# Performance work log

Measured on AMD Instinct MI355X. Metric: run time of the kernel, lower is better.

## Reference

```python
import math
import jax
import jax.numpy as jnp
from jax import lax

D_MODEL = 1024
BATCH = 16
SEQ = 2048
DEPTH = 4

GRID_W = 64
CTX_LEN = 256
HEAD_DIM = 64
DN_HEADS = 4
DN_WIDTH = DN_HEADS * HEAD_DIM
DN_CHUNK = 64
CONV_W = 5
SWA_HEADS = 8
SWA_KV_HEADS = 2
SWA_GROUP = SWA_HEADS // SWA_KV_HEADS
SWA_WIDTH = SWA_HEADS * HEAD_DIM
SWA_KV_WIDTH = SWA_KV_HEADS * HEAD_DIM
WINDOW = 128
SWA_BLOCK = 128
ROPE_BASE = 10000.0
HG_HEADS = 4
HG_WIDTH = HG_HEADS * HEAD_DIM
HG_CHUNK = 64
D_MIX = DN_WIDTH + SWA_WIDTH + HG_WIDTH
D_FF = 4 * D_MODEL
N_MOD = 6
EPS = 1e-6
F32 = jnp.float32
IN_SIZES = (3 * DN_WIDTH, DN_WIDTH, 2 * DN_HEADS, 2 * DN_HEADS,
            SWA_WIDTH, SWA_KV_WIDTH, SWA_KV_WIDTH,
            HG_WIDTH, 2 * HG_WIDTH, HG_WIDTH, HG_WIDTH)
D_IN = 4 * DN_WIDTH + 4 * DN_HEADS + SWA_WIDTH + 2 * SWA_KV_WIDTH + 5 * HG_WIDTH


def rmsnorm(x, gain):
    xf = x.astype(F32)
    y = xf * lax.rsqrt(jnp.mean(xf * xf, axis=-1, keepdims=True) + EPS)
    return (y * gain.astype(F32)).astype(x.dtype)


def modulate(h, shift, scale):
    return h * (1 + scale) + shift


def to_heads(a, n):
    B, T, _ = a.shape
    return a.reshape(B, T, n, -1).transpose(0, 2, 1, 3)


def from_heads(a):
    B, H, T, d = a.shape
    return a.transpose(0, 2, 1, 3).reshape(B, T, H * d)


def l2norm(a):
    a = a.astype(F32)
    return a * lax.rsqrt(jnp.sum(a * a, axis=-1, keepdims=True) + EPS)


def head_norm_gate(o, gain, gate):
    o = o * lax.rsqrt(jnp.mean(o * o, axis=-1, keepdims=True) + EPS) * gain.astype(F32)
    return (from_heads(o) * jax.nn.silu(gate.astype(F32))).astype(gate.dtype)


def centred_conv(a, w):
    pad = CONV_W // 2
    return lax.conv_general_dilated(a, w[:, None, :], (1,), [(pad, pad)],
                                    dimension_numbers=('NWC', 'WIO', 'NWC'),
                                    feature_group_count=a.shape[-1])


def split_in(p):
    out, start = [], 0
    for size in IN_SIZES:
        out.append(p[..., start:start + size])
        start += size
    return out


def flip_t(a, d):
    return jnp.flip(a, axis=2) if d else a


def to_chunks(a, C):
    B, H, T = a.shape[:3]
    return jnp.moveaxis(a.reshape((B, H, T // C, C) + a.shape[3:]), 2, 0)


def from_chunks(a):
    a = jnp.moveaxis(a, 0, 2)
    return a.reshape(a.shape[:2] + (-1,) + a.shape[4:])


def axial_rope_tables(T):
    rows = T // GRID_W
    row = jnp.repeat(jnp.arange(rows), GRID_W).astype(F32)
    col = jnp.tile(jnp.arange(GRID_W), rows).astype(F32)
    half = HEAD_DIM // 2
    inv = ROPE_BASE ** (-jnp.arange(0, half, 2, dtype=F32) / half)
    ang = jnp.concatenate([row[:, None] * inv, col[:, None] * inv], axis=-1)
    return jnp.cos(ang), jnp.sin(ang)


def apply_rope(a, cos, sin):
    a1, a2 = a[..., :HEAD_DIM // 2], a[..., HEAD_DIM // 2:]
    return jnp.concatenate([a1 * cos - a2 * sin, a1 * sin + a2 * cos], axis=-1)


def gated_delta_scan(q, k, v, beta, g, S0):
    C = DN_CHUNK
    tri = jnp.tril(jnp.ones((C, C), bool))
    strict = jnp.tril(jnp.ones((C, C), bool), -1)
    eye = jnp.eye(C, dtype=F32)

    def step(S, blk):
        qi, ki, vi, bi, gi = blk
        gc = jnp.cumsum(gi, axis=-1)
        decay = jnp.exp(jnp.where(tri, gc[..., :, None] - gc[..., None, :], -jnp.inf))
        kb = ki * bi[..., None]
        a = jnp.where(strict, jnp.einsum('bhid,bhjd->bhij', kb, ki) * decay, 0.0) + eye
        rhs = jnp.concatenate([vi * bi[..., None], kb * jnp.exp(gc)[..., None]], axis=-1)
        uw = lax.linalg.triangular_solve(a, rhs, left_side=True, lower=True, unit_diagonal=True)
        u, w = uw[..., :HEAD_DIM], uw[..., HEAD_DIM:]
        v_new = u - jnp.einsum('bhck,bhkv->bhcv', w, S)
        scores = jnp.einsum('bhid,bhjd->bhij', qi, ki) * decay
        o = (jnp.einsum('bhck,bhkv->bhcv', qi * jnp.exp(gc)[..., None], S)
             + jnp.einsum('bhij,bhjv->bhiv', scores, v_new))
        g_last = gc[..., -1:]
        S = (S * jnp.exp(g_last)[..., None]
             + jnp.einsum('bhck,bhcv->bhkv', ki * jnp.exp(g_last - gc)[..., None], v_new))
        return S, o

    S, o = lax.scan(step, S0, tuple(to_chunks(t, C) for t in (q, k, v, beta, g)))
    return from_chunks(o), S


def gla_scan(q, k, v, logf, S0):
    C = HG_CHUNK
    tri = jnp.tril(jnp.ones((C, C), bool))[:, :, None]

    def step(S, blk):
        qi, ki, vi, lfi = blk
        bc = jnp.cumsum(lfi, axis=2)
        decay = jnp.exp(jnp.where(tri, bc[:, :, :, None, :] - bc[:, :, None, :, :], -jnp.inf))
        scores = jnp.einsum('bhik,bhijk,bhjk->bhij', qi, decay, ki)
        o = (jnp.einsum('bhij,bhjv->bhiv', scores, vi)
             + jnp.einsum('bhck,bhkv->bhcv', qi * jnp.exp(bc), S))
        b_last = bc[:, :, -1:, :]
        S = (S * jnp.exp(b_last)[:, :, 0, :, None]
             + jnp.einsum('bhck,bhcv->bhkv', ki * jnp.exp(b_last - bc), vi))
        return S, o

    S, o = lax.scan(step, S0, tuple(to_chunks(t, C) for t in (q, k, v, logf)))
    return from_chunks(o), S


def deltanet_group(p_lat, p_ctx, conv_w, A_log, dt_bias, norm_g, need_ctx):
    def prep(qkv, a, b):
        qkv = jax.nn.silu(centred_conv(qkv, conv_w))
        q, k, v = jnp.split(qkv, 3, axis=-1)
        q = l2norm(to_heads(q, DN_HEADS)) * HEAD_DIM ** -0.5
        k = l2norm(to_heads(k, DN_HEADS))
        v = to_heads(v, DN_HEADS).astype(F32)
        B, T, _ = a.shape
        a = a.reshape(B, T, 2, DN_HEADS).astype(F32)
        g = -jnp.exp(A_log.astype(F32)) * jax.nn.softplus(a + dt_bias.astype(F32))
        beta = jax.nn.sigmoid(b.reshape(B, T, 2, DN_HEADS).astype(F32))
        return q, k, v, g.transpose(2, 0, 3, 1), beta.transpose(2, 0, 3, 1)

    qkv_l, gate_l, a_l, b_l = p_lat
    qkv_c, gate_c, a_c, b_c = p_ctx
    ql, kl, vl, gl, bl = prep(qkv_l, a_l, b_l)
    qc, kc, vc, gc, bc = prep(qkv_c, a_c, b_c)
    B, H = ql.shape[:2]
    o_l = jnp.zeros_like(vl)
    o_c = jnp.zeros_like(vc)
    for d in range(2):
        S0 = jnp.zeros((B, H, HEAD_DIM, HEAD_DIM), F32)
        oc, S_ctx = gated_delta_scan(flip_t(qc, d), flip_t(kc, d), flip_t(vc, d),
                                     flip_t(bc[d], d), flip_t(gc[d], d), S0)
        ol, _ = gated_delta_scan(flip_t(ql, d), flip_t(kl, d), flip_t(vl, d),
                                 flip_t(bl[d], d), flip_t(gl[d], d), S_ctx)
        o_l = o_l + flip_t(ol, d)
        o_c = o_c + flip_t(oc, d)
    y_l = head_norm_gate(o_l, norm_g, gate_l)
    y_c = head_norm_gate(o_c, norm_g, gate_c) if need_ctx else None
    return y_l, y_c


def swa_group(q_l, k_l, v_l, q_c, k_c, v_c, sink, cos, sin, need_ctx):
    B, T, _ = q_l.shape
    L = k_c.shape[1]
    nb, Bk = T // SWA_BLOCK, SWA_BLOCK
    scale = HEAD_DIM ** -0.5
    ql = apply_rope(to_heads(q_l, SWA_HEADS).astype(F32), cos, sin) * scale
    kl = apply_rope(to_heads(k_l, SWA_KV_HEADS).astype(F32), cos, sin)
    vl = to_heads(v_l, SWA_KV_HEADS).astype(F32)
    kc = to_heads(k_c, SWA_KV_HEADS).astype(F32)
    vc = to_heads(v_c, SWA_KV_HEADS).astype(F32)
    sink = sink.astype(F32).reshape(SWA_KV_HEADS, SWA_GROUP)
    qb = ql.reshape(B, SWA_KV_HEADS, SWA_GROUP, nb, Bk, HEAD_DIM)

    def band(a):
        ap = jnp.pad(a, ((0, 0), (0, 0), (Bk, Bk), (0, 0))).reshape(B, SWA_KV_HEADS, nb + 2, Bk, HEAD_DIM)
        return jnp.concatenate([ap[:, :, :-2], ap[:, :, 1:-1], ap[:, :, 2:]], axis=3)

    kb, vb = band(kl), band(vl)
    blk = jnp.arange(nb)[:, None]
    qpos = blk * Bk + jnp.arange(Bk)[None, :]
    kpos = (blk - 1) * Bk + jnp.arange(3 * Bk)[None, :]
    valid = ((jnp.abs(qpos[:, :, None] - kpos[:, None, :]) <= WINDOW)
             & (kpos[:, None, :] >= 0) & (kpos[:, None, :] < T))
    s_loc = jnp.where(valid, jnp.einsum('bhgnqd,bhnkd->bhgnqk', qb, kb), -jnp.inf)
    s_ctx = jnp.einsum('bhgnqd,bhld->bhgnql', qb, kc)
    s_sink = jnp.broadcast_to(sink[None, :, :, None, None, None], s_loc.shape[:-1] + (1,))
    p = jax.nn.softmax(jnp.concatenate([s_loc, s_ctx, s_sink], axis=-1), axis=-1)
    o = (jnp.einsum('bhgnqk,bhnkd->bhgnqd', p[..., :3 * Bk], vb)
         + jnp.einsum('bhgnql,bhld->bhgnqd', p[..., 3 * Bk:3 * Bk + L], vc))
    y_l = from_heads(o.reshape(B, SWA_HEADS, T, HEAD_DIM)).astype(q_l.dtype)
    y_c = None
    if need_ctx:
        qc = (to_heads(q_c, SWA_HEADS).astype(F32) * scale).reshape(B, SWA_KV_HEADS, SWA_GROUP, L, HEAD_DIM)
        s_cc = jnp.einsum('bhgld,bhmd->bhglm', qc, kc)
        s_sk = jnp.broadcast_to(sink[None, :, :, None, None], s_cc.shape[:-1] + (1,))
        pc = jax.nn.softmax(jnp.concatenate([s_cc, s_sk], axis=-1), axis=-1)
        oc = jnp.einsum('bhglm,bhmd->bhgld', pc[..., :L], vc)
        y_c = from_heads(oc.reshape(B, SWA_HEADS, L, HEAD_DIM)).astype(q_c.dtype)
    return y_l, y_c


def hgrn2_group(p_lat, p_ctx, lb, norm_g, need_ctx):
    lbh = lb.astype(F32).reshape(2, HG_HEADS, HEAD_DIM)

    def prep(q, f, i):
        B, T, _ = f.shape
        z = f.reshape(B, T, 2, HG_HEADS, HEAD_DIM).astype(F32)
        logf = jnp.logaddexp(jnp.log(lbh), jnp.log1p(-lbh) + jax.nn.log_sigmoid(z))
        k = (1 - lbh) * jax.nn.sigmoid(-z)
        perm = (2, 0, 3, 1, 4)
        return (to_heads(q, HG_HEADS).astype(F32), to_heads(i, HG_HEADS).astype(F32),
                k.transpose(perm), logf.transpose(perm))

    q_l, f_l, i_l, gate_l = p_lat
    q_c, f_c, i_c, gate_c = p_ctx
    ql, vl, kl, lfl = prep(q_l, f_l, i_l)
    qc, vc, kc, lfc = prep(q_c, f_c, i_c)
    B = ql.shape[0]
    o_l = jnp.zeros_like(vl)
    o_c = jnp.zeros_like(vc)
    for d in range(2):
        S0 = jnp.zeros((B, HG_HEADS, HEAD_DIM, HEAD_DIM), F32)
        oc, S_ctx = gla_scan(flip_t(qc, d), flip_t(kc[d], d), flip_t(vc, d), flip_t(lfc[d], d), S0)
        ol, _ = gla_scan(flip_t(ql, d), flip_t(kl[d], d), flip_t(vl, d), flip_t(lfl[d], d), S_ctx)
        o_l = o_l + flip_t(ol, d)
        o_c = o_c + flip_t(oc, d)
    y_l = head_norm_gate(o_l, norm_g, gate_l)
# ... rest of the reference not shown
```

## Files before the change

### kernel.hip

```cpp
#include <hip/hip_runtime.h>
#include <hip/hip_cooperative_groups.h>
#include <cstdio>
#include <cstdint>
namespace cg = cooperative_groups;

__device__ __forceinline__ int lane_id_fresh() { unsigned m = ~0u; asm volatile("" : "+s"(m)); return (int)__builtin_amdgcn_mbcnt_hi(m, __builtin_amdgcn_mbcnt_lo(m, 0u)); }
namespace pg8 {
#define PG8_LAS __attribute__((address_space(3)))
typedef unsigned short bf16_t;
typedef short bf16x8 __attribute__((ext_vector_type(8)));
typedef float f32x4 __attribute__((ext_vector_type(4)));
typedef unsigned u32x4 __attribute__((ext_vector_type(4)));
constexpr int BM = 256, BK = 64, HALF = 128, HTB = HALF * BK * 2  , STAGE_BYTES = 8 * HTB, NXCD = 8, WGM = 8;

__host__ __device__ __forceinline__ int lds_byte(int r, int c) { const int st = (r >> 4) * 2 + (c >> 5), rr = r & 15, cc = c & 31, ob = rr * 64 + cc * 2; return st * 1024 + (ob ^ (((ob >> 9) & 1) << 5)); }
__host__ __device__ __forceinline__ void stage_rc(int b, int& R, int& C) { const int st = b / 1024, sb = b % 1024, swz = sb ^ (((sb >> 9) & 1) << 5); R = (st >> 1) * 16 + swz / 64; C = (st & 1) * 32 + (swz % 64) / 2; }
__host__ __device__ __forceinline__ int perm32(int rho) { const int n = rho >> 4, i = rho & 15; return 8 * (i >> 2) + 4 * n + (i & 3); }

struct Unit { int pm, pn, ks; };
struct Gemm { const bf16_t* A; const bf16_t* Bt; int M, N, K, ldk; };

struct StaticOrder {
    int nM, nN, nwg, G, c;
    __host__ __device__ void init(int M, int N, int G_, int c_) { nM = M / BM; nN = N / BM; nwg = nM * nN; G = G_; c = c_; }
// ... 386 lines not shown
            for (int ks = 0; ks < 32; ++ks) { u32x4 av = *(const u32x4*)(hp + ks * 32); if (!ok) av = (u32x4){0u, 0u, 0u, 0u};
                const bf16x8 bv = *(const LAS bf16x8*)(wab + fr * WST + ks * 32 + fq * 8);
                c = __builtin_amdgcn_mfma_f32_16x16x32_bf16(__builtin_bit_cast(bf16x8, av), bv, c, 0, 0, 0); }
#pragma unroll
            for (int j = 0; j < 4; ++j) { const int k2 = b0 + fq * 4 + j; if (k2 < nrows) AB[(size_t)(gw + k2 * NGW) * 16 + fr] = c[j]; }
        }
    }
}

constexpr int SST = 68;
constexpr int HST = 72;
__device__ __forceinline__ bf16x8 ldA_perm(const LAS bf16_t* base, int row, int s, int fq) {
    const LAS bf16_t* ap = base + row * HST + s * 32 + fq * 4; const u32x2 lo = *(const LAS u32x2*)ap, hi = *(const LAS u32x2*)(ap + 16);
    u32x4 av; av[0] = lo[0]; av[1] = lo[1]; av[2] = hi[0]; av[3] = hi[1]; return __builtin_bit_cast(bf16x8, av);
}
__device__ __forceinline__ bf16x8 packB(const f32x4& a, const f32x4& b) {
    u32x4 pb; pb[0] = bf1(a[0]) | ((unsigned)bf1(a[1]) << 16); pb[1] = bf1(a[2]) | ((unsigned)bf1(a[3]) << 16); pb[2] = bf1(b[0]) | ((unsigned)bf1(b[1]) << 16); pb[3] = bf1(b[2]) | ((unsigned)bf1(b[3]) << 16);
    return __builtin_bit_cast(bf16x8, pb);
}
__device__ __forceinline__ void phase_dnprep(const Params& p, int l, LAS unsigned char* lds, const int wvs) {
    const int tid = wvs * 64 + lane_id_fresh();
    constexpr int RST = 200;
    LAS float* qs = (LAS float*)lds; LAS float* ks = qs + 64 * SST; LAS float* vs = ks + 64 * SST; LAS bf16_t* RAW = (LAS bf16_t*)(vs + 64 * SST);
    const bf16_t* P = (const bf16_t*)(p.ws + WS_P);
    bf16_t* QKV = (bf16_t*)(p.ws + WS_QKV);
    const float* cw = p.dn_conv + (size_t)l * 5 * 768;
    const int c4 = tid % 48, tg = tid / 48;
    LAS float* cdst = ((c4 >> 4) == 0 ? qs : ((c4 >> 4) == 1 ? ks : vs)) + (c4 & 15) * 4;
    for (int it = blockIdx.x; it < BATCH * 36 * 4; it += gridDim.x) {
        const int h = it & 3, bc = it >> 2, b = bc / 36, nc = bc - b * 36;
        const int base = b * TPB + nc * 64, lo = b * TPB + (nc < 4 ? 0 : CTX), hi = b * TPB + (nc < 4 ? CTX : TPB);
        float wc[5][4];
        { const int ch = c4 * 4, pcol = (ch >> 6) * 256 + h * 64 + (ch & 63);
#pragma unroll
          for (int t = 0; t < 5; ++t) { const f32x4 w4 = *(const f32x4*)(cw + t * 768 + pcol); wc[t][0] = w4[0]; wc[t][1] = w4[1]; wc[t][2] = w4[2]; wc[t][3] = w4[3]; } }
#pragma unroll
        for (int k = 0; k < 4; ++k) { const int q = tid + NTHR * k; if (q < 68 * 24) { const int rr = q / 24, pc = q - rr * 24; const int r = base - 2 + rr;
            const u32x4 v = (r >= lo && r < hi) ? *(const u32x4*)(P + (size_t)r * NP + (pc >> 3) * 256 + h * 64 + (pc & 7) * 8) : (u32x4){0u, 0u, 0u, 0u};
            *(LAS u32x4*)(RAW + rr * RST + pc * 8) = v; } }
        __syncthreads();
        if (tid < 480) {
#pragma unroll
            for (int m = 0; m < 7; ++m) { const int pp = tg + 10 * m; if (pp < 64) { float a0 = 0.f, a1 = 0.f, a2 = 0.f, a3 = 0.f;
#pragma unroll
                for (int t = 0; t < 5; ++t) { const u32x2 raw = *(const LAS u32x2*)(RAW + (pp + t) * RST + c4 * 4);
                    a0 += bflo(raw[0]) * wc[t][0]; a1 += bfhi(raw[0]) * wc[t][1]; a2 += bflo(raw[1]) * wc[t][2]; a3 += bfhi(raw[1]) * wc[t][3]; }
                f32x4 o; o[0] = a0 / (1.f + __expf(-a0)); o[1] = a1 / (1.f + __expf(-a1)); o[2] = a2 / (1.f + __expf(-a2)); o[3] = a3 / (1.f + __expf(-a3));
                *(LAS f32x4*)(cdst + pp * SST) = o; } } }
        __syncthreads();
        { const int t = tid >> 3, part = tid & 7;
          const f32x4 q0 = *(const LAS f32x4*)(qs + t * SST + part * 8), q1 = *(const LAS f32x4*)(qs + t * SST + part * 8 + 4);
          const f32x4 k0 = *(const LAS f32x4*)(ks + t * SST + part * 8), k1 = *(const LAS f32x4*)(ks + t * SST + part * 8 + 4);
          const f32x4 v0 = *(const LAS f32x4*)(vs + t * SST + part * 8), v1 = *(const LAS f32x4*)(vs + t * SST + part * 8 + 4);
          float sq = (q0[0] * q0[0] + q0[1] * q0[1]) + (q0[2] * q0[2] + q0[3] * q0[3]) + (q1[0] * q1[0] + q1[1] * q1[1]) + (q1[2] * q1[2] + q1[3] * q1[3]);
          float sk = (k0[0] * k0[0] + k0[1] * k0[1]) + (k0[2] * k0[2] + k0[3] * k0[3]) + (k1[0] * k1[0] + k1[1] * k1[1]) + (k1[2] * k1[2] + k1[3] * k1[3]);
          sq = sum8(sq); sk = sum8(sk);
          const float rq = rsqrtf(sq + EPS) * 0.125f, rk = rsqrtf(sk + EPS);
          u32x4 qo, ko, vo;
          qo[0] = pk2(q0[0] * rq, q0[1] * rq); qo[1] = pk2(q0[2] * rq, q0[3] * rq); qo[2] = pk2(q1[0] * rq, q1[1] * rq); qo[3] = pk2(q1[2] * rq, q1[3] * rq);
          ko[0] = pk2(k0[0] * rk, k0[1] * rk); ko[1] = pk2(k0[2] * rk, k0[3] * rk); ko[2] = pk2(k1[0] * rk, k1[1] * rk); ko[3] = pk2(k1[2] * rk, k1[3] * rk);
          vo[0] = pk2(v0[0], v0[1]); vo[1] = pk2(v0[2], v0[3]); vo[2] = pk2(v1[0], v1[1]); vo[3] = pk2(v1[2], v1[3]);
          bf16_t* dst = QKV + ((size_t)(base + t) * 4 + h) * 192 + part * 8;
          *(u32x4*)dst = qo; *(u32x4*)(dst + 64) = ko; *(u32x4*)(dst + 128) = vo; }
        __syncthreads();
    }
    { bf16_t* Pw = (bf16_t*)(p.ws + WS_P); const float* rc = (const float*)(p.ws + WS_ROPE); const float* rs = rc + 2048 * 32;
      const int gt = blockIdx.x * NTHR + tid, GT = gridDim.x * NTHR;
      for (int idx = gt; idx < BATCH * SEQ * 8; idx += GT) { const int rl = idx >> 3, rem = idx & 7, kh = rem >> 2, g = rem & 3;
          const int bb = rl >> 11, t = rl & 2047;
          bf16_t* pp = Pw + (size_t)(bb * TPB + CTX + t) * NP + PC_SK + kh * 64 + g * 8;
          const u32x4 r1 = *(const u32x4*)pp, r2 = *(const u32x4*)(pp + 32);
          const f32x4 c0 = *(const f32x4*)(rc + t * 32 + g * 8), c1 = *(const f32x4*)(rc + t * 32 + g * 8 + 4), s0 = *(const f32x4*)(rs + t * 32 + g * 8), s1 = *(const f32x4*)(rs + t * 32 + g * 8 + 4);
          u32x4 o1, o2;
#pragma unroll
          for (int e = 0; e < 4; ++e) { const float xa = bflo(r1[e]), xb = bfhi(r1[e]), ya = bflo(r2[e]), yb = bfhi(r2[e]);
              const float ca = e < 2 ? c0[2 * e] : c1[2 * e - 4], cb = e < 2 ? c0[2 * e + 1] : c1[2 * e - 3], sa = e < 2 ? s0[2 * e] : s1[2 * e - 4], sb = e < 2 ? s0[2 * e + 1] : s1[2 * e - 3];
              o1[e] = pk2(xa * ca - ya * sa, xb * cb - yb * sb); o2[e] = pk2(xa * sa + ya * ca, xb * sb + yb * cb); }
          *(u32x4*)pp = o1; *(u32x4*)(pp + 32) = o2; } }
}

__device__ __forceinline__ void dn_seq(const Params& p, int l, int s, LAS unsigned char* lds, const int wvs) {
    const int tid = wvs * 64 + lane_id_fresh(); const int lane = tid & 63;
    const int b = s >> 3, h = (s >> 1) & 3, d = s & 1;
    LAS bf16_t* QH = (LAS bf16_t*)lds; LAS bf16_t* KH = QH + 64 * HST; LAS bf16_t* VB = KH + 64 * HST; LAS bf16_t* KTT = VB + 64 * HST; LAS bf16_t* LM = KTT + 64 * HST; LAS bf16_t* SCM = LM + 64 * HST; LAS bf16_t* OB = SCM + 64 * HST;
    LAS float* LF = (LAS float*)(OB + 64 * HST);
    LAS bf16_t* DI = (LAS bf16_t*)(LF + 4 * 16 * 17);
    LAS float* GC = (LAS float*)(DI + 4 * 16 * 24); LAS float* EG = GC + 64; LAS float* BETA = EG + 64; LAS float* GL = BETA + 64;
    const bf16_t* QKV = (const bf16_t*)(p.ws + WS_QKV);
    const float* AB = (const float*)(p.ws + WS_AB);
    bf16_t* OD = (bf16_t*)(p.ws + WS_OD) + (size_t)d * M * 512 + h * 64;
    const float nA = -expf(p.dn_A_log[(l * 2 + d) * 4 + h]); const float dtb = p.dn_dt_bias[(l * 2 + d) * 4 + h];
    const int fr = lane & 15, fq = lane >> 4;
    const int V = wvs & 3, half = wvs >> 2;
    const f32x4 zero4 = (f32x4){0.f, 0.f, 0.f, 0.f};
    u32x4 praw[3]; float pa = 0.f, pb_ = 0.f;
    { const int nc0 = d == 0 ? 0 : 3; const int base0 = b * TPB + nc0 * 64;
#pragma unroll
      for (int k = 0; k < 3; ++k) { const int q = tid + NTHR * k; const int rr = q / 24, pc = q - rr * 24; praw[k] = *(const u32x4*)(QKV + ((size_t)(base0 + rr) * 4 + h) * 192 + pc * 8); }
      if (wvs == 0) { const int r = base0 + (d ? 63 - lane : lane); pa = AB[(size_t)r * 16 + d * 4 + h]; pb_ = AB[(size_t)r * 16 + 8 + d * 4 + h]; } }
    f32x4 Sacc[4];
#pragma unroll
    for (int T = 0; T < 4; ++T) Sacc[T] = zero4;
    for (int ci = 0; ci < 36; ++ci) {
        const int nc = d == 0 ? ci : (ci < 4 ? 3 - ci : 39 - ci);
        const int base = b * TPB + nc * 64;
#pragma unroll
        for (int k = 0; k < 3; ++k) { const int q = tid + NTHR * k; const int rr = q / 24, pc = q - rr * 24; const int t = d ? 63 - rr : rr;
            LAS bf16_t* dst = (pc < 8 ? QH : (pc < 16 ? KH : VB)) + t * HST + (pc & 7) * 8; *(LAS u32x4*)dst = praw[k]; }
        const float a_in = pa, b_in = pb_;
        if (ci + 1 < 36) { const int c2 = ci + 1; const int nc2 = d == 0 ? c2 : (c2 < 4 ? 3 - c2 : 39 - c2); const int base2 = b * TPB + nc2 * 64;
#pragma unroll
            for (int k = 0; k < 3; ++k) { const int q = tid + NTHR * k; const int rr = q / 24, pc = q - rr * 24; praw[k] = *(const u32x4*)(QKV + ((size_t)(base2 + rr) * 4 + h) * 192 + pc * 8); }
            if (wvs == 0) { const int r = base2 + (d ? 63 - lane : lane); pa = AB[(size_t)r * 16 + d * 4 + h]; pb_ = AB[(size_t)r * 16 + 8 + d * 4 + h]; } }
        if (wvs == 0) { const float xs = a_in + dtb; const float sp = xs > 15.f ? xs : (xs < -15.f ? __expf(xs) : __logf(1.f + __expf(xs))); float x = nA * sp;
#pragma unroll
            for (int o = 1; o < 64; o <<= 1) { const float y = __shfl_up(x, o); if (lane >= o) x += y; }
            GC[lane] = x; EG[lane] = __expf(x); BETA[lane] = 1.f / (1.f + __expf(-b_in)); if (lane == 63) { GL[0] = x; GL[1] = __expf(x); } }
        __syncthreads();
        { const int t = tid >> 3, part = tid & 7; const u32x4 kr = *(const LAS u32x4*)(KH + t * HST + part * 8); const float ekt = __expf(GL[0] - GC[t]);
#pragma unroll
          for (int e = 0; e < 4; ++e) { KTT[(part * 8 + 2 * e) * HST + t] = bf1(bflo(kr[e]) * ekt); KTT[(part * 8 + 2 * e + 1) * HST + t] = bf1(bfhi(kr[e]) * ekt); } }
        { const int I = wvs >> 1;
#pragma unroll
          for (int jj = 0; jj < 2; ++jj) { const int J = 2 * (wvs & 1) + jj; f32x4 ckk = zero4, cqk = zero4;
#pragma unroll
              for (int kk = 0; kk < 2; ++kk) { const bf16x8 Ak = *(const LAS bf16x8*)(KH + (I * 16 + fr) * HST + kk * 32 + fq * 8), Aq = *(const LAS bf16x8*)(QH + (I * 16 + fr) * HST + kk * 32 + fq * 8);
                  const bf16x8 B = *(const LAS bf16x8*)(KH + (J * 16 + fr) * HST + kk * 32 + fq * 8);
                  ckk = __builtin_amdgcn_mfma_f32_16x16x32_bf16(Ak, B, ckk, 0, 0, 0); cqk = __builtin_amdgcn_mfma_f32_16x16x32_bf16(Aq, B, cqk, 0, 0, 0); }
              const int j = J * 16 + fr; const float gj = GC[j];
#pragma unroll
              for (int r = 0; r < 4; ++r) { const int i = I * 16 + fq * 4 + r; const float dec = __expf(fminf(GC[i] - gj, 0.f));
                  const float lv = j < i ? BETA[i] * ckk[r] * dec : 0.f, sv = j <= i ? cqk[r] * dec : 0.f;
                  LM[i * HST + j] = bf1(lv); SCM[i * HST + j] = bf1(sv); if (I == J) LF[(I * 16 + fq * 4 + r) * 17 + fr] = lv; } }
          if ((2 * (wvs & 1) == I) || (2 * (wvs & 1) + 1 == I)) { asm volatile("s_waitcnt lgkmcnt(0)" ::: "memory");
              if (lane < 16) { const int c = lane; float x[16];
#pragma unroll
                  for (int i = 0; i < 16; ++i) { float acc = (i == c) ? 1.f : 0.f;
#pragma unroll
                      for (int j2 = 0; j2 < i; ++j2) acc -= LF[(I * 16 + i) * 17 + j2] * x[j2];
                      x[i] = acc; DI[(I * 16 + i) * 24 + c] = bf1(acc); } } } }
        __syncthreads();
        f32x4 R[4], QS[2];
        { bf16x8 Bs[2];
#pragma unroll
          for (int s2 = 0; s2 < 2; ++s2) Bs[s2] = packB(Sacc[2 * s2], Sacc[2 * s2 + 1]);
#pragma unroll
          for (int I = 0; I < 4; ++I) { f32x4 c = zero4;
#pragma unroll
              for (int s2 = 0; s2 < 2; ++s2) c = __builtin_amdgcn_mfma_f32_16x16x32_bf16(ldA_perm(KH, I * 16 + fr, s2, fq), Bs[s2], c, 0, 0, 0);
#pragma unroll
              for (int r = 0; r < 4; ++r) { const int i = I * 16 + fq * 4 + r; R[I][r] = BETA[i] * (bflo((unsigned)VB[i * HST + V * 16 + fr]) - EG[i] * c[r]); } }
#pragma unroll
          for (int ii = 0; ii < 2; ++ii) { const int I = 2 * half + ii; f32x4 c = zero4;
#pragma unroll
              for (int s2 = 0; s2 < 2; ++s2) c = __builtin_amdgcn_mfma_f32_16x16x32_bf16(ldA_perm(QH, I * 16 + fr, s2, fq), Bs[s2], c, 0, 0, 0);
              QS[ii] = c; } }
        bf16x8 Bx0, Bx1;
        { bf16x8 AD[4];
#pragma unroll
          for (int I = 0; I < 4; ++I) { const u32x2 lo = *(const LAS u32x2*)(DI + (I * 16 + fr) * 24 + fq * 4); u32x4 av; av[0] = lo[0]; av[1] = lo[1]; av[2] = 0u; av[3] = 0u; AD[I] = __builtin_bit_cast(bf16x8, av); }
          const f32x4 X0 = __builtin_amdgcn_mfma_f32_16x16x32_bf16(AD[0], packB(R[0], zero4), zero4, 0, 0, 0);
          f32x4 T1 = __builtin_amdgcn_mfma_f32_16x16x32_bf16(ldA_perm(LM, 16 + fr, 0, fq), packB(X0, zero4), zero4, 0, 0, 0);
          const f32x4 X1 = __builtin_amdgcn_mfma_f32_16x16x32_bf16(AD[1], packB(R[1] - T1, zero4), zero4, 0, 0, 0);
          Bx0 = packB(X0, X1);
          f32x4 T2 = __builtin_amdgcn_mfma_f32_16x16x32_bf16(ldA_perm(LM, 32 + fr, 0, fq), Bx0, zero4, 0, 0, 0);
          const f32x4 X2 = __builtin_amdgcn_mfma_f32_16x16x32_bf16(AD[2], packB(R[2] - T2, zero4), zero4, 0, 0, 0);
          f32x4 T3 = __builtin_amdgcn_mfma_f32_16x16x32_bf16(ldA_perm(LM, 48 + fr, 0, fq), Bx0, zero4, 0, 0, 0);
          T3 = __builtin_amdgcn_mfma_f32_16x16x32_bf16(ldA_perm(LM, 48 + fr, 1, fq), packB(X2, zero4), T3, 0, 0, 0);
          const f32x4 X3 = __builtin_amdgcn_mfma_f32_16x16x32_bf16(AD[3], packB(R[3] - T3, zero4), zero4, 0, 0, 0);
          Bx1 = packB(X2, X3); }
#pragma unroll
        for (int ii = 0; ii < 2; ++ii) { const int I = 2 * half + ii; f32x4 c;
#pragma unroll
            for (int r = 0; r < 4; ++r) c[r] = EG[I * 16 + fq * 4 + r] * QS[ii][r];
            c = __builtin_amdgcn_mfma_f32_16x16x32_bf16(ldA_perm(SCM, I * 16 + fr, 0, fq), Bx0, c, 0, 0, 0);
            c = __builtin_amdgcn_mfma_f32_16x16x32_bf16(ldA_perm(SCM, I * 16 + fr, 1, fq), Bx1, c, 0, 0, 0);
#pragma unroll
            for (int r = 0; r < 4; ++r) OB[(I * 16 + fq * 4 + r) * HST + V * 16 + fr] = bf1(c[r]); }
        { const float egl = GL[1];
#pragma unroll
          for (int T = 0; T < 4; ++T) { f32x4 c = Sacc[T] * egl;
              c = __builtin_amdgcn_mfma_f32_16x16x32_bf16(ldA_perm(KTT, T * 16 + fr, 0, fq), Bx0, c, 0, 0, 0);
              c = __builtin_amdgcn_mfma_f32_16x16x32_bf16(ldA_perm(KTT, T * 16 + fr, 1, fq), Bx1, c, 0, 0, 0);
              Sacc[T] = c; } }
        __syncthreads();
#pragma unroll
        for (int it = 0; it < 4; ++it) { const int idx = tid + NTHR * it; const int i = idx >> 5, c2 = (idx & 31) * 2; const int row = base + (d ? 63 - i : i);
            *(unsigned*)(OD + (size_t)row * 512 + c2) = *(const LAS unsigned*)(OB + i * HST + c2); }
    }
    __syncthreads();
}

__device__ __forceinline__ void hg_seq(const Params& p, int l, int s, LAS unsigned char* lds, const int wvs) {
    const int tid = wvs * 64 + lane_id_fresh(); const int lane = tid & 63;
    const int b = s >> 3, h = (s >> 1) & 3, d = s & 1;
    constexpr int BUFB = 5 * 64 * HST * 2;
    LAS bf16_t* SC = (LAS bf16_t*)(lds + 2 * BUFB); LAS bf16_t* OB = SC + 64 * HST;
    LAS float* GS = (LAS float*)(OB + 64 * HST); LAS float* EBL = GS + 256;
    const bf16_t* P = (const bf16_t*)(p.ws + WS_P);
    bf16_t* OD = (bf16_t*)(p.ws + WS_OD) + (size_t)d * M * 512 + 256 + h * 64;
    const bool isA = wvs < 4;
    const int kx = tid & 63, g = wvs & 3;
    const float lb = ((const float*)(p.ws + WS_LB))[(d * DEPTH + l) * 256 + h * 64 + kx];
    const int fr = lane & 15, fq = lane >> 4, V = wvs & 3;
    f32x4 Sacc[4];
#pragma unroll
    for (int T = 0; T < 4; ++T) Sacc[T] = (f32x4){0.f, 0.f, 0.f, 0.f};
    unsigned short rq[16], rz[16], rv[16];
    float qv[16], kv[16], bc[16];
#define HG_BASE(ci) (b * TPB + ((d == 0) ? (ci) : ((ci) < 4 ? 3 - (ci) : 39 - (ci))) * 64)
#define HG_LOADRAW(ci) do { const int base_ = HG_BASE(ci); _Pragma("unroll") for (int e = 0; e < 16; ++e) { const int t = g * 16 + e; const int pp = d ? 63 - t : t; const bf16_t* rp = P + (size_t)(base_ + pp) * NP + h * 64 + kx; \
        rq[e] = rp[PC_HQ]; rz[e] = rp[PC_HF + d * 256]; rv[e] = rp[PC_HI]; } } while (0)
#define HG_A1(buf) do { LAS bf16_t* VT_ = (LAS bf16_t*)(lds + (buf) * BUFB) + 4 * 64 * HST; float run = 0.f; \
        _Pragma("unroll") for (int e = 0; e < 16; ++e) { const float z = bflo(rz[e]); const float sg = __builtin_amdgcn_rcpf(1.f + __expf(-z)); const float f = lb + (1.f - lb) * sg; \
            run += __logf(f); bc[e] = run; kv[e] = (1.f - lb) * (1.f - sg); qv[e] = bflo(rq[e]); VT_[kx * HST + g * 16 + e] = rv[e]; } \
        GS[g * 64 + kx] = run; } while (0)
#define HG_A2(buf) do { LAS bf16_t* QT_ = (LAS bf16_t*)(lds + (buf) * BUFB); LAS bf16_t* KT_ = QT_ + 64 * HST; LAS bf16_t* QP_ = KT_ + 64 * HST; LAS bf16_t* KTT_ = QP_ + 64 * HST; \
        const float g0 = GS[kx], g1 = GS[64 + kx], g2 = GS[128 + kx], g3 = GS[192 + kx]; const float mid = g0 + g1, bl = (g0 + g1) + (g2 + g3); \
        const float off = (g > 0 ? g0 : 0.f) + (g > 1 ? g1 : 0.f) + (g > 2 ? g2 : 0.f); \
        if (g == 3) EBL[(buf) * 64 + kx] = __expf(bl); \
        _Pragma("unroll") for (int e = 0; e < 16; ++e) { const int t = g * 16 + e; const float bce = bc[e] + off; const float E = fminf(fmaxf(bce - mid, -80.f), 80.f); \
            QT_[t * HST + kx] = bf1(qv[e] * __expf(E)); KT_[t * HST + kx] = bf1(kv[e] * __expf(-E)); \
            QP_[t * HST + kx] = bf1(qv[e] * __expf(bce)); KTT_[kx * HST + t] = bf1(kv[e] * __expf(bl - bce)); } } while (0)
    if (isA) { HG_LOADRAW(0); HG_A1(0); }
    __syncthreads();
    if (isA) { HG_A2(0); HG_LOADRAW(1); }
    __syncthreads();
    for (int ci = 0; ci < 36; ++ci) {
        const int cur = ci & 1, nxt = cur ^ 1;
        LAS bf16_t* QT = (LAS bf16_t*)(lds + cur * BUFB); LAS bf16_t* KT = QT + 64 * HST; LAS bf16_t* QP = KT + 64 * HST; LAS bf16_t* KTT = QP + 64 * HST; LAS bf16_t* VT = KTT + 64 * HST;
        if (isA) { if (ci + 1 < 36) HG_A1(nxt); }
        else {
            if (ci > 0) { const int basep = HG_BASE(ci - 1); const int u = tid - 256;
#pragma unroll
                for (int it = 0; it < 8; ++it) { const int idx = u + 256 * it; const int i = idx >> 5, c2 = (idx & 31) * 2; const int row = basep + (d ? 63 - i : i);
                    *(unsigned*)(OD + (size_t)row * 512 + c2) = *(const LAS unsigned*)(OB + i * HST + c2); } }
            { const int I = V;
#pragma unroll
              for (int J = 0; J < 4; ++J) { f32x4 c = (f32x4){0.f, 0.f, 0.f, 0.f};
                  if (J <= I) {
#pragma unroll
                      for (int kk = 0; kk < 2; ++kk) { const bf16x8 A = *(const LAS bf16x8*)(QT + (I * 16 + fr) * HST + kk * 32 + fq * 8); const bf16x8 B = *(const LAS bf16x8*)(KT + (J * 16 + fr) * HST + kk * 32 + fq * 8);
                          c = __builtin_amdgcn_mfma_f32_16x16x32_bf16(A, B, c, 0, 0, 0); } }
#pragma unroll
                  for (int r = 0; r < 4; ++r) { const int i = I * 16 + fq * 4 + r, j = J * 16 + fr; SC[i * HST + j] = bf1(j <= i ? c[r] : 0.f); } } }
        }
        __syncthreads();
        if (isA) { if (ci + 1 < 36) { HG_A2(nxt); if (ci + 2 < 36) HG_LOADRAW(ci + 2); } }
        else {
            bf16x8 Bs[2], Bv[2];
#pragma unroll
            for (int s2 = 0; s2 < 2; ++s2) { Bs[s2] = packB(Sacc[2 * s2], Sacc[2 * s2 + 1]); Bv[s2] = *(const LAS bf16x8*)(VT + (V * 16 + fr) * HST + s2 * 32 + fq * 8); }
#pragma unroll
            for (int I = 0; I < 4; ++I) { f32x4 o = (f32x4){0.f, 0.f, 0.f, 0.f};
#pragma unroll
                for (int s2 = 0; s2 < 2; ++s2) o = __builtin_amdgcn_mfma_f32_16x16x32_bf16(ldA_perm(QP, I * 16 + fr, s2, fq), Bs[s2], o, 0, 0, 0);
#pragma unroll
                for (int s2 = 0; s2 < 2; ++s2) { const bf16x8 A = *(const LAS bf16x8*)(SC + (I * 16 + fr) * HST + s2 * 32 + fq * 8); o = __builtin_amdgcn_mfma_f32_16x16x32_bf16(A, Bv[s2], o, 0, 0, 0); }
#pragma unroll
                for (int r = 0; r < 4; ++r) OB[(I * 16 + fq * 4 + r) * HST + V * 16 + fr] = bf1(o[r]); }
#pragma unroll
            for (int T = 0; T < 4; ++T) { f32x4 c;
#pragma unroll
                for (int r = 0; r < 4; ++r) c[r] = Sacc[T][r] * EBL[cur * 64 + T * 16 + fq * 4 + r];
#pragma unroll
                for (int s2 = 0; s2 < 2; ++s2) { const bf16x8 A = *(const LAS bf16x8*)(KTT + (T * 16 + fr) * HST + s2 * 32 + fq * 8); c = __builtin_amdgcn_mfma_f32_16x16x32_bf16(A, Bv[s2], c, 0, 0, 0); }
                Sacc[T] = c; }
        }
        __syncthreads();
    }
    if (!isA) { const int basep = HG_BASE(35); const int u = tid - 256;
#pragma unroll
        for (int it = 0; it < 8; ++it) { const int idx = u + 256 * it; const int i = idx >> 5, c2 = (idx & 31) * 2; const int row = basep + (d ? 63 - i : i);
// ... 311 lines not shown
```

Measured before the change: 6.220 ms.

## Warp-specialise DeltaNet chunk loop into producer/consumer waves with double-buffered LDS

The DeltaNet sequential chunk scan is split so four producer waves load QKV, compute gates, the intra-chunk decay matrices and the triangular inverse for the next chunk while four consumer waves run the state update and output for the current chunk. Chunk tiles are double-buffered in LDS, and output rows are written one chunk late. The intent is to overlap the intra-chunk prep with the serial state recurrence and remove one barrier per chunk. In exchange it uses more LDS and registers per block, and each consumer wave now handles all four row tiles of Q·S.

```diff
diff --git a/kernel.hip b/kernel.hip
--- a/kernel.hip
+++ b/kernel.hip
@@ -492,113 +492,131 @@
 __device__ __forceinline__ void dn_seq(const Params& p, int l, int s, LAS unsigned char* lds, const int wvs) {
     const int tid = wvs * 64 + lane_id_fresh(); const int lane = tid & 63;
     const int b = s >> 3, h = (s >> 1) & 3, d = s & 1;
-    LAS bf16_t* QH = (LAS bf16_t*)lds; LAS bf16_t* KH = QH + 64 * HST; LAS bf16_t* VB = KH + 64 * HST; LAS bf16_t* KTT = VB + 64 * HST; LAS bf16_t* LM = KTT + 64 * HST; LAS bf16_t* SCM = LM + 64 * HST; LAS bf16_t* OB = SCM + 64 * HST;
-    LAS float* LF = (LAS float*)(OB + 64 * HST);
-    LAS bf16_t* DI = (LAS bf16_t*)(LF + 4 * 16 * 17);
-    LAS float* GC = (LAS float*)(DI + 4 * 16 * 24); LAS float* EG = GC + 64; LAS float* BETA = EG + 64; LAS float* GL = BETA + 64;
+    constexpr int TILEB = 64 * HST * 2, BUFB = 6 * TILEB + 4 * 16 * 24 * 2 + 1024;
+    LAS bf16_t* OB = (LAS bf16_t*)(lds + 2 * BUFB); LAS float* LF = (LAS float*)(lds + 2 * BUFB + TILEB);
     const bf16_t* QKV = (const bf16_t*)(p.ws + WS_QKV);
     const float* AB = (const float*)(p.ws + WS_AB);
     bf16_t* OD = (bf16_t*)(p.ws + WS_OD) + (size_t)d * M * 512 + h * 64;
     const float nA = -expf(p.dn_A_log[(l * 2 + d) * 4 + h]); const float dtb = p.dn_dt_bias[(l * 2 + d) * 4 + h];
-    const int fr = lane & 15, fq = lane >> 4;
-    const int V = wvs & 3, half = wvs >> 2;
+    const int fr = lane & 15, fq = lane >> 4, V = wvs & 3;
+    const bool isP = wvs < 4;
     const f32x4 zero4 = (f32x4){0.f, 0.f, 0.f, 0.f};
-    u32x4 praw[3]; float pa = 0.f, pb_ = 0.f;
-    { const int nc0 = d == 0 ? 0 : 3; const int base0 = b * TPB + nc0 * 64;
-#pragma unroll
-      for (int k = 0; k < 3; ++k) { const int q = tid + NTHR * k; const int rr = q / 24, pc = q - rr * 24; praw[k] = *(const u32x4*)(QKV + ((size_t)(base0 + rr) * 4 + h) * 192 + pc * 8); }
-      if (wvs == 0) { const int r = base0 + (d ? 63 - lane : lane); pa = AB[(size_t)r * 16 + d * 4 + h]; pb_ = AB[(size_t)r * 16 + 8 + d * 4 + h]; } }
-    f32x4 Sacc[4];
-#pragma unroll
-    for (int T = 0; T < 4; ++T) Sacc[T] = zero4;
-    for (int ci = 0; ci < 36; ++ci) {
-        const int nc = d == 0 ? ci : (ci < 4 ? 3 - ci : 39 - ci);
-        const int base = b * TPB + nc * 64;
-#pragma unroll
-        for (int k = 0; k < 3; ++k) { const int q = tid + NTHR * k; const int rr = q / 24, pc = q - rr * 24; const int t = d ? 63 - rr : rr;
-            LAS bf16_t* dst = (pc < 8 ? QH : (pc < 16 ? KH : VB)) + t * HST + (pc & 7) * 8; *(LAS u32x4*)dst = praw[k]; }
-        const float a_in = pa, b_in = pb_;
-        if (ci + 1 < 36) { const int c2 = ci + 1; const int nc2 = d == 0 ? c2 : (c2 < 4 ? 3 - c2 : 39 - c2); const int base2 = b * TPB + nc2 * 64;
-#pragma unroll
-            for (int k = 0; k < 3; ++k) { const int q = tid + NTHR * k; const int rr = q / 24, pc = q - rr * 24; praw[k] = *(const u32x4*)(QKV + ((size_t)(base2 + rr) * 4 + h) * 192 + pc * 8); }
-            if (wvs == 0) { const int r = base2 + (d ? 63 - lane : lane); pa = AB[(size_t)r * 16 + d * 4 + h]; pb_ = AB[(size_t)r * 16 + 8 + d * 4 + h]; } }
-        if (wvs == 0) { const float xs = a_in + dtb; const float sp = xs > 15.f ? xs : (xs < -15.f ? __expf(xs) : __logf(1.f + __expf(xs))); float x = nA * sp;
-#pragma unroll
-            for (int o = 1; o < 64; o <<= 1) { const float y = __shfl_up(x, o); if (lane >= o) x += y; }
-            GC[lane] = x; EG[lane] = __expf(x); BETA[lane] = 1.f / (1.f + __expf(-b_in)); if (lane == 63) { GL[0] = x; GL[1] = __expf(x); } }
-        __syncthreads();
-        { const int t = tid >> 3, part = tid & 7; const u32x4 kr = *(const LAS u32x4*)(KH + t * HST + part * 8); const float ekt = __expf(GL[0] - GC[t]);
-#pragma unroll
-          for (int e = 0; e < 4; ++e) { KTT[(part * 8 + 2 * e) * HST + t] = bf1(bflo(kr[e]) * ekt); KTT[(part * 8 + 2 * e + 1) * HST + t] = bf1(bfhi(kr[e]) * ekt); } }
-        { const int I = wvs >> 1;
-#pragma unroll
-          for (int jj = 0; jj < 2; ++jj) { const int J = 2 * (wvs & 1) + jj; f32x4 ckk = zero4, cqk = zero4;
-#pragma unroll
-              for (int kk = 0; kk < 2; ++kk) { const bf16x8 Ak = *(const LAS bf16x8*)(KH + (I * 16 + fr) * HST + kk * 32 + fq * 8), Aq = *(const LAS bf16x8*)(QH + (I * 16 + fr) * HST + kk * 32 + fq * 8);
-                  const bf16x8 B = *(const LAS bf16x8*)(KH + (J * 16 + fr) * HST + kk * 32 + fq * 8);
-                  ckk = __builtin_amdgcn_mfma_f32_16x16x32_bf16(Ak, B, ckk, 0, 0, 0); cqk = __builtin_amdgcn_mfma_f32_16x16x32_bf16(Aq, B, cqk, 0, 0, 0); }
-              const int j = J * 16 + fr; const float gj = GC[j];
-#pragma unroll
-              for (int r = 0; r < 4; ++r) { const int i = I * 16 + fq * 4 + r; const float dec = __expf(fminf(GC[i] - gj, 0.f));
-                  const float lv = j < i ? BETA[i] * ckk[r] * dec : 0.f, sv = j <= i ? cqk[r] * dec : 0.f;
-                  LM[i * HST + j] = bf1(lv); SCM[i * HST + j] = bf1(sv); if (I == J) LF[(I * 16 + fq * 4 + r) * 17 + fr] = lv; } }
-          if ((2 * (wvs & 1) == I) || (2 * (wvs & 1) + 1 == I)) { asm volatile("s_waitcnt lgkmcnt(0)" ::: "memory");
-              if (lane < 16) { const int c = lane; float x[16];
-#pragma unroll
-                  for (int i = 0; i < 16; ++i) { float acc = (i == c) ? 1.f : 0.f;
-#pragma unroll
-                      for (int j2 = 0; j2 < i; ++j2) acc -= LF[(I * 16 + i) * 17 + j2] * x[j2];
-                      x[i] = acc; DI[(I * 16 + i) * 24 + c] = bf1(acc); } } } }
-        __syncthreads();
-        f32x4 R[4], QS[2];
-        { bf16x8 Bs[2];
-#pragma unroll
-          for (int s2 = 0; s2 < 2; ++s2) Bs[s2] = packB(Sacc[2 * s2], Sacc[2 * s2 + 1]);
-#pragma unroll
-          for (int I = 0; I < 4; ++I) { f32x4 c = zero4;
-#pragma unroll
-              for (int s2 = 0; s2 < 2; ++s2) c = __builtin_amdgcn_mfma_f32_16x16x32_bf16(ldA_perm(KH, I * 16 + fr, s2, fq), Bs[s2], c, 0, 0, 0);
-#pragma unroll
-              for (int r = 0; r < 4; ++r) { const int i = I * 16 + fq * 4 + r; R[I][r] = BETA[i] * (bflo((unsigned)VB[i * HST + V * 16 + fr]) - EG[i] * c[r]); } }
-#pragma unroll
-          for (int ii = 0; ii < 2; ++ii) { const int I = 2 * half + ii; f32x4 c = zero4;
-#pragma unroll
-              for (int s2 = 0; s2 < 2; ++s2) c = __builtin_amdgcn_mfma_f32_16x16x32_bf16(ldA_perm(QH, I * 16 + fr, s2, fq), Bs[s2], c, 0, 0, 0);
-              QS[ii] = c; } }
-        bf16x8 Bx0, Bx1;
-        { bf16x8 AD[4];
-#pragma unroll
-          for (int I = 0; I < 4; ++I) { const u32x2 lo = *(const LAS u32x2*)(DI + (I * 16 + fr) * 24 + fq * 4); u32x4 av; av[0] = lo[0]; av[1] = lo[1]; av[2] = 0u; av[3] = 0u; AD[I] = __builtin_bit_cast(bf16x8, av); }
-          const f32x4 X0 = __builtin_amdgcn_mfma_f32_16x16x32_bf16(AD[0], packB(R[0], zero4), zero4, 0, 0, 0);
-          f32x4 T1 = __builtin_amdgcn_mfma_f32_16x16x32_bf16(ldA_perm(LM, 16 + fr, 0, fq), packB(X0, zero4), zero4, 0, 0, 0);
-          const f32x4 X1 = __builtin_amdgcn_mfma_f32_16x16x32_bf16(AD[1], packB(R[1] - T1, zero4), zero4, 0, 0, 0);
-          Bx0 = packB(X0, X1);
-          f32x4 T2 = __builtin_amdgcn_mfma_f32_16x16x32_bf16(ldA_perm(LM, 32 + fr, 0, fq), Bx0, zero4, 0, 0, 0);
-          const f32x4 X2 = __builtin_amdgcn_mfma_f32_16x16x32_bf16(AD[2], packB(R[2] - T2, zero4), zero4, 0, 0, 0);
-          f32x4 T3 = __builtin_amdgcn_mfma_f32_16x16x32_bf16(ldA_perm(LM, 48 + fr, 0, fq), Bx0, zero4, 0, 0, 0);
-          T3 = __builtin_amdgcn_mfma_f32_16x16x32_bf16(ldA_perm(LM, 48 + fr, 1, fq), packB(X2, zero4), T3, 0, 0, 0);
-          const f32x4 X3 = __builtin_amdgcn_mfma_f32_16x16x32_bf16(AD[3], packB(R[3] - T3, zero4), zero4, 0, 0, 0);
-          Bx1 = packB(X2, X3); }
-#pragma unroll
-        for (int ii = 0; ii < 2; ++ii) { const int I = 2 * half + ii; f32x4 c;
-#pragma unroll
-            for (int r = 0; r < 4; ++r) c[r] = EG[I * 16 + fq * 4 + r] * QS[ii][r];
-            c = __builtin_amdgcn_mfma_f32_16x16x32_bf16(ldA_perm(SCM, I * 16 + fr, 0, fq), Bx0, c, 0, 0, 0);
-            c = __builtin_amdgcn_mfma_f32_16x16x32_bf16(ldA_perm(SCM, I * 16 + fr, 1, fq), Bx1, c, 0, 0, 0);
-#pragma unroll
-            for (int r = 0; r < 4; ++r) OB[(I * 16 + fq * 4 + r) * HST + V * 16 + fr] = bf1(c[r]); }
-        { const float egl = GL[1];
-#pragma unroll
-          for (int T = 0; T < 4; ++T) { f32x4 c = Sacc[T] * egl;
-              c = __builtin_amdgcn_mfma_f32_16x16x32_bf16(ldA_perm(KTT, T * 16 + fr, 0, fq), Bx0, c, 0, 0, 0);
-              c = __builtin_amdgcn_mfma_f32_16x16x32_bf16(ldA_perm(KTT, T * 16 + fr, 1, fq), Bx1, c, 0, 0, 0);
-              Sacc[T] = c; } }
-        __syncthreads();
-#pragma unroll
-        for (int it = 0; it < 4; ++it) { const int idx = tid + NTHR * it; const int i = idx >> 5, c2 = (idx & 31) * 2; const int row = base + (d ? 63 - i : i);
-            *(unsigned*)(OD + (size_t)row * 512 + c2) = *(const LAS unsigned*)(OB + i * HST + c2); }
-    }
+    u32x4 praw[6]; float pa = 0.f, pb_ = 0.f;
+    f32x4 Sacc[4], R[4], QS[4];
+#pragma unroll
+    for (int T = 0; T < 4; ++T) { Sacc[T] = zero4; R[T] = zero4; QS[T] = zero4; }
+#define DN_BASE(ci) (b * TPB + ((d == 0) ? (ci) : ((ci) < 4 ? 3 - (ci) : 39 - (ci))) * 64)
+#define DN_LOADRAW(ci) do { const int base_ = DN_BASE(ci); _Pragma("unroll") for (int k = 0; k < 6; ++k) { const int q = tid + 256 * k; const int rr = q / 24, pc = q - rr * 24; \
+            praw[k] = *(const u32x4*)(QKV + ((size_t)(base_ + rr) * 4 + h) * 192 + pc * 8); } \
+        if (wvs == 0) { const int r_ = base_ + (d ? 63 - lane : lane); pa = AB[(size_t)r_ * 16 + d * 4 + h]; pb_ = AB[(size_t)r_ * 16 + 8 + d * 4 + h]; } } while (0)
+#define DN_S1(buf) do { LAS bf16_t* QH_ = (LAS bf16_t*)(lds + (buf) * BUFB); LAS float* SCL_ = (LAS float*)(lds + (buf) * BUFB + 6 * TILEB + 4 * 16 * 24 * 2); \
+        _Pragma("unroll") for (int k = 0; k < 6; ++k) { const int q = tid + 256 * k; const int rr = q / 24, pc = q - rr * 24; const int t = d ? 63 - rr : rr; \
+            *(LAS u32x4*)(QH_ + (pc >> 3) * 64 * HST + t * HST + (pc & 7) * 8) = praw[k]; } \
+        if (wvs == 0) { const float xs = pa + dtb; const float sp = xs > 15.f ? xs : (xs < -15.f ? __expf(xs) : __logf(1.f + __expf(xs))); float x = nA * sp; \
+            _Pragma("unroll") for (int o = 1; o < 64; o <<= 1) { const float y = __shfl_up(x, o); if (lane >= o) x += y; } \
+            SCL_[lane] = x; SCL_[64 + lane] = __expf(x); SCL_[128 + lane] = __builtin_amdgcn_rcpf(1.f + __expf(-pb_)); if (lane == 63) { SCL_[192] = x; SCL_[193] = __expf(x); } } } while (0)
+    if (isP) { DN_LOADRAW(0); DN_S1(0); }
     __syncthreads();
+    for (int ci = -1; ci < 36; ++ci) {
+        const int cur = ci & 1, nxt = cur ^ 1;
+        LAS bf16_t* QH = (LAS bf16_t*)(lds + cur * BUFB); LAS bf16_t* KH = QH + 64 * HST; LAS bf16_t* VB = KH + 64 * HST; LAS bf16_t* KTT = VB + 64 * HST; LAS bf16_t* LM = KTT + 64 * HST; LAS bf16_t* SCM = LM + 64 * HST;
+        LAS bf16_t* DI = SCM + 64 * HST; LAS float* GC = (LAS float*)(DI + 4 * 16 * 24); LAS float* EG = GC + 64; LAS float* BETA = EG + 64; LAS float* GL = BETA + 64;
+        if (isP) { if (ci >= 0 && ci + 1 < 36) DN_S1(nxt); }
+        else if (ci >= 0) {
+            if (ci > 0) { const int basep = DN_BASE(ci - 1); const int u = tid - 256;
+#pragma unroll
+                for (int it = 0; it < 8; ++it) { const int idx = u + 256 * it; const int i = idx >> 5, c2 = (idx & 31) * 2; const int row = basep + (d ? 63 - i : i);
+                    *(unsigned*)(OD + (size_t)row * 512 + c2) = *(const LAS unsigned*)(OB + i * HST + c2); } }
+            bf16x8 Bs[2];
+#pragma unroll
+            for (int s2 = 0; s2 < 2; ++s2) Bs[s2] = packB(Sacc[2 * s2], Sacc[2 * s2 + 1]);
+#pragma unroll
+            for (int I = 0; I < 4; ++I) { f32x4 c = zero4, cq = zero4;
+#pragma unroll
+                for (int s2 = 0; s2 < 2; ++s2) { c = __builtin_amdgcn_mfma_f32_16x16x32_bf16(ldA_perm(KH, I * 16 + fr, s2, fq), Bs[s2], c, 0, 0, 0); cq = __builtin_amdgcn_mfma_f32_16x16x32_bf16(ldA_perm(QH, I * 16 + fr, s2, fq), Bs[s2], cq, 0, 0, 0); }
+#pragma unroll
+                for (int r = 0; r < 4; ++r) { const int i = I * 16 + fq * 4 + r; R[I][r] = BETA[i] * (bflo((unsigned)VB[i * HST + V * 16 + fr]) - EG[i] * c[r]); QS[I][r] = EG[i] * cq[r]; } }
+        }
+        __syncthreads();
+        if (isP) {
+            const int pb2 = (ci < 0) ? 0 : nxt;
+            if (ci + 1 < 36) {
+                LAS bf16_t* QHn = (LAS bf16_t*)(lds + pb2 * BUFB); LAS bf16_t* KHn = QHn + 64 * HST; LAS bf16_t* KTTn = KHn + 2 * 64 * HST; LAS bf16_t* LMn = KTTn + 64 * HST; LAS bf16_t* SCMn = LMn + 64 * HST;
+                LAS bf16_t* DIn = SCMn + 64 * HST; LAS float* GCn = (LAS float*)(DIn + 4 * 16 * 24); LAS float* BETAn = GCn + 128; LAS float* GLn = GCn + 192;
+                { const int t = tid >> 2, part = tid & 3; const float ekt = __expf(GLn[0] - GCn[t]);
+#pragma unroll
+                  for (int hh = 0; hh < 2; ++hh) { const u32x4 kr = *(const LAS u32x4*)(KHn + t * HST + part * 16 + hh * 8);
+#pragma unroll
+                      for (int e = 0; e < 4; ++e) { KTTn[(part * 16 + hh * 8 + 2 * e) * HST + t] = bf1(bflo(kr[e]) * ekt); KTTn[(part * 16 + hh * 8 + 2 * e + 1) * HST + t] = bf1(bfhi(kr[e]) * ekt); } } }
+                { const int I = wvs;
+                  float gci[4], bti[4], gcj[4];
+#pragma unroll
+                  for (int r = 0; r < 4; ++r) { gci[r] = GCn[I * 16 + fq * 4 + r]; bti[r] = BETAn[I * 16 + fq * 4 + r]; gcj[r] = GCn[r * 16 + fr]; }
+#pragma unroll
+                  for (int J = 0; J < 4; ++J) { f32x4 ckk = zero4, cqk = zero4;
+                      if (J <= I) {
+#pragma unroll
+                          for (int kk = 0; kk < 2; ++kk) { const bf16x8 Ak = *(const LAS bf16x8*)(KHn + (I * 16 + fr) * HST + kk * 32 + fq * 8), Aq = *(const LAS bf16x8*)(QHn + (I * 16 + fr) * HST + kk * 32 + fq * 8);
+                              const bf16x8 B = *(const LAS bf16x8*)(KHn + (J * 16 + fr) * HST + kk * 32 + fq * 8);
+                              ckk = __builtin_amdgcn_mfma_f32_16x16x32_bf16(Ak, B, ckk, 0, 0, 0); cqk = __builtin_amdgcn_mfma_f32_16x16x32_bf16(Aq, B, cqk, 0, 0, 0); } }
+                      const int j = J * 16 + fr; const float gj = gcj[J];
+#pragma unroll
+                      for (int r = 0; r < 4; ++r) { const int i = I * 16 + fq * 4 + r; const float dec = __expf(fminf(gci[r] - gj, 0.f));
+                          const float lvv = bti[r] * ckk[r] * dec, svv = cqk[r] * dec;
+                          const float lv = j < i ? lvv : 0.f, sv = j <= i ? svv : 0.f;
+                          LMn[i * HST + j] = bf1(lv); SCMn[i * HST + j] = bf1(sv); if (I == J) LF[(I * 16 + fq * 4 + r) * 20 + fr] = lv; } }
+                  asm volatile("s_waitcnt lgkmcnt(0)" ::: "memory");
+                  { const int c = lane & 15; float x[16];
+#pragma unroll
+                    for (int i = 0; i < 16; ++i) { float acc = (i == c) ? 1.f : 0.f;
+#pragma unroll
+                        for (int j4 = 0; j4 < (i + 3) / 4; ++j4) { const f32x4 Lr = *(const LAS f32x4*)(LF + (I * 16 + i) * 20 + j4 * 4);
+#pragma unroll
+                            for (int e = 0; e < 4; ++e) if (j4 * 4 + e < i) acc -= Lr[e] * x[j4 * 4 + e]; }
+                        x[i] = acc; }
+                    if (lane < 16) {
+#pragma unroll
+                        for (int i = 0; i < 16; ++i) DIn[(I * 16 + i) * 24 + c] = bf1(x[i]); } } }
+                if (ci + 2 < 36) DN_LOADRAW(ci + 2);
+            }
+        } else if (ci >= 0) {
+            bf16x8 Bx0, Bx1;
+            { bf16x8 AD[4];
+#pragma unroll
+              for (int I = 0; I < 4; ++I) { const u32x2 lo = *(const LAS u32x2*)(DI + (I * 16 + fr) * 24 + fq * 4); u32x4 av; av[0] = lo[0]; av[1] = lo[1]; av[2] = 0u; av[3] = 0u; AD[I] = __builtin_bit_cast(bf16x8, av); }
+              const f32x4 X0 = __builtin_amdgcn_mfma_f32_16x16x32_bf16(AD[0], packB(R[0], zero4), zero4, 0, 0, 0);
+              f32x4 T1 = __builtin_amdgcn_mfma_f32_16x16x32_bf16(ldA_perm(LM, 16 + fr, 0, fq), packB(X0, zero4), zero4, 0, 0, 0);
+              const f32x4 X1 = __builtin_amdgcn_mfma_f32_16x16x32_bf16(AD[1], packB(R[1] - T1, zero4), zero4, 0, 0, 0);
+              Bx0 = packB(X0, X1);
+              f32x4 T2 = __builtin_amdgcn_mfma_f32_16x16x32_bf16(ldA_perm(LM, 32 + fr, 0, fq), Bx0, zero4, 0, 0, 0);
+              const f32x4 X2 = __builtin_amdgcn_mfma_f32_16x16x32_bf16(AD[2], packB(R[2] - T2, zero4), zero4, 0, 0, 0);
+              f32x4 T3 = __builtin_amdgcn_mfma_f32_16x16x32_bf16(ldA_perm(LM, 48 + fr, 0, fq), Bx0, zero4, 0, 0, 0);
+              T3 = __builtin_amdgcn_mfma_f32_16x16x32_bf16(ldA_perm(LM, 48 + fr, 1, fq), packB(X2, zero4), T3, 0, 0, 0);
+              const f32x4 X3 = __builtin_amdgcn_mfma_f32_16x16x32_bf16(AD[3], packB(R[3] - T3, zero4), zero4, 0, 0, 0);
+              Bx1 = packB(X2, X3); }
+#pragma unroll
+            for (int I = 0; I < 4; ++I) { f32x4 c = QS[I];
+                c = __builtin_amdgcn_mfma_f32_16x16x32_bf16(ldA_perm(SCM, I * 16 + fr, 0, fq), Bx0, c, 0, 0, 0);
+                c = __builtin_amdgcn_mfma_f32_16x16x32_bf16(ldA_perm(SCM, I * 16 + fr, 1, fq), Bx1, c, 0, 0, 0);
+#pragma unroll
+                for (int r = 0; r < 4; ++r) OB[(I * 16 + fq * 4 + r) * HST + V * 16 + fr] = bf1(c[r]); }
+            { const float egl = GL[1];
+#pragma unroll
+              for (int T = 0; T < 4; ++T) { f32x4 c = Sacc[T] * egl;
+                  c = __builtin_amdgcn_mfma_f32_16x16x32_bf16(ldA_perm(KTT, T * 16 + fr, 0, fq), Bx0, c, 0, 0, 0);
+                  c = __builtin_amdgcn_mfma_f32_16x16x32_bf16(ldA_perm(KTT, T * 16 + fr, 1, fq), Bx1, c, 0, 0, 0);
+                  Sacc[T] = c; } }
+        }
+        __syncthreads();
+    }
+    if (!isP) { const int basep = DN_BASE(35); const int u = tid - 256;
+#pragma unroll
+        for (int it = 0; it < 8; ++it) { const int idx = u + 256 * it; const int i = idx >> 5, c2 = (idx & 31) * 2; const int row = basep + (d ? 63 - i : i);
+            *(unsigned*)(OD + (size_t)row * 512 + c2) = *(const LAS unsigned*)(OB + i * HST + c2); } }
+    __syncthreads();
+#undef DN_BASE
+#undef DN_LOADRAW
+#undef DN_S1
 }
 
 __device__ __forceinline__ void hg_seq(const Params& p, int l, int s, LAS unsigned char* lds, const int wvs) {
```

New measurement: 6.120 ms. About the same (-1.6%).
